# Optimization experiments

Measured on AMD Instinct MI355X. Metric: run time of the kernel, lower is better.

Reference implementation:

```python
"""Hybrid decoder trunk: DEPTH layers of parallel head groups (dilated sliding-window attention + HGRN2 gated linear recurrence), memory cross-attention and squared-ReLU MLP.

Inputs:  x (BATCH, SEQ, D_MODEL), mem (BATCH, N_MEM, D_MODEL), per-layer parameters stacked on a leading DEPTH axis.
Output:  (BATCH, SEQ, D_MODEL).
"""
import math
import jax, jax.numpy as jnp
from jax import lax
import numpy as np

D_MODEL = 1024
BATCH = 32
SEQ = 2048
DEPTH = 2

N_MEM = 256
EPS = 1e-6
NEG = -1e30
F_MIN = 1e-12
ATT_HEADS = 8
ATT_HEAD_DIM = 64
ATT_W = ATT_HEADS * ATT_HEAD_DIM
DILATED_PATTERNS = ((128, 1), (512, 4), (2048, 16))
BLK = 128
HG_HEADS = 4
HG_HEAD_DIM = 128
HG_W = HG_HEADS * HG_HEAD_DIM
HG_CHUNK = 32
MIX_W = ATT_W + HG_W
IN_W = 3 * ATT_W + 4 * HG_W
MEM_HEADS = 4
MEM_HEAD_DIM = D_MODEL // MEM_HEADS
D_FF = 4 * D_MODEL


def rms_norm(x, g):
    xf = x.astype(jnp.float32)
    y = xf * lax.rsqrt(jnp.mean(xf * xf, axis=-1, keepdims=True) + EPS)
    return (y * g.astype(jnp.float32)).astype(x.dtype)


def dilated_branch(q, k, v, window, dilation, slopes):
    """Causal dilated sliding window. q,k,v: (B,S,H,E) float32.
    Query t attends to t, t-d, t-2d, ... down to t-window. Keys are gathered by stride:
    positions with equal residue mod d form a subsequence on which the pattern is a
    banded window of window//d steps, swept in blocks of BLK queries (current + previous block of keys).
    Returns normalised output (B,S,H,E) and log-sum-exp (B,S,H)."""
    B_, S_, H_, E_ = q.shape
    steps = window // dilation
    L = S_ // dilation
    nb = -(-L // BLK)
    Lp = nb * BLK

    def split(t):
        t = t.reshape(B_, L, dilation, H_, E_).transpose(0, 2, 3, 1, 4)
        t = jnp.pad(t, ((0, 0), (0, 0), (0, 0), (0, Lp - L), (0, 0)))
        return t.reshape(B_, dilation, H_, nb, BLK, E_)

    def with_prev(t):
        prev = jnp.pad(t, ((0, 0), (0, 0), (0, 0), (1, 0), (0, 0), (0, 0)))[:, :, :, :-1]
        return jnp.concatenate([prev, t], axis=-2)

    qb = split(q)
    kx = with_prev(split(k))
    vx = with_prev(split(v))
    s = jnp.einsum('bdhnqe,bdhnke->bdhnqk', qb, kx) * (1.0 / math.sqrt(E_))
    qi = jnp.arange(BLK)[:, None]
    kj = jnp.arange(2 * BLK)[None, :]
    step = qi + BLK - kj
    blk = jnp.arange(nb)[:, None, None]
    valid = (step >= 0) & (step <= steps) & (blk * BLK + kj - BLK >= 0)
    bias = -slopes[:, None, None, None] * (step * dilation).astype(jnp.float32)[None, None]
    s = jnp.where(valid, s + bias, NEG)
    lse = jax.nn.logsumexp(s, axis=-1)
    p = jnp.where(valid, jnp.exp(s - lse[..., None]), 0.0)
    o = jnp.einsum('bdhnqk,bdhnke->bdhnqe', p, vx)
    o = o.reshape(B_, dilation, H_, Lp, E_)[:, :, :, :L].transpose(0, 3, 1, 2, 4).reshape(B_, S_, H_, E_)
    lse = lse.reshape(B_, dilation, H_, Lp)[..., :L].transpose(0, 3, 1, 2).reshape(B_, S_, H_)
    return o, lse


def hgrn2_recurrence(q, f_logit, i, lb):
    """HGRN2: f = lb + (1-lb) sigmoid(f_logit); S_t = diag(f_t) S_{t-1} + (1-f_t) i_t^T; o_t = S_t^T q_t.
    q, f_logit, i: (B,S,H,K); lb: (H,K). Chunkwise: exact intra-chunk pairwise decays, scan over chunks."""
    B_, S_, H_, K_ = q.shape
    q = jax.nn.silu(q.astype(jnp.float32))
    i = i.astype(jnp.float32)
    fl = f_logit.astype(jnp.float32)
    f = lb + (1.0 - lb) * jax.nn.sigmoid(fl)
    log_f = jnp.log(jnp.maximum(f, F_MIN))
    k = (1.0 - lb) * jax.nn.sigmoid(-fl)
    n = S_ // HG_CHUNK

    def chunks(t):
        return t.reshape(B_, n, HG_CHUNK, H_, K_).transpose(1, 0, 3, 2, 4)

    qc, kc, vc, gc = chunks(q), chunks(k), chunks(i), chunks(log_f)
    bc = jnp.cumsum(gc, axis=-2)
    causal = jnp.tril(jnp.ones((HG_CHUNK, HG_CHUNK), dtype=bool))[:, :, None]

    def step(state, inp):
        qt, kt, vt, bt = inp
        diff = bt[..., :, None, :] - bt[..., None, :, :]
        decay = jnp.where(causal, jnp.exp(jnp.where(causal, diff, 0.0)), 0.0)
        scores = jnp.einsum('bhtk,bhsk,bhtsk->bhts', qt, kt, decay)
        o = jnp.einsum('bhts,bhsv->bhtv', scores, vt) + jnp.einsum('bhtk,bhkv->bhtv', qt * jnp.exp(bt), state)
        b_last = bt[..., -1:, :]
        state = jnp.exp(b_last[..., 0, :])[..., None] * state + jnp.einsum('bhsk,bhsv->bhkv', kt * jnp.exp(b_last - bt), vt)
        return state, o

    state0 = jnp.zeros((B_, H_, K_, K_), jnp.float32)
    _, o = lax.scan(step, state0, (qc, kc, vc, bc))
    return o.transpose(1, 0, 3, 2, 4).reshape(B_, S_, H_, K_)


def setup_inputs(seed: int = 0) -> dict:
    key = jax.random.key(seed)
    ks = jax.random.split(key, 20)
    f32 = jnp.float32

    def w(k, shape, fan_in):
        return jax.random.normal(k, shape, f32) * fan_in ** -0.5

    def gain(k, shape):
        return 1.0 + 0.02 * jax.random.normal(k, shape, f32)

    return {
        "x": jax.random.normal(ks[0], (BATCH, SEQ, D_MODEL), f32),
        "mem": jax.random.normal(ks[1], (BATCH, N_MEM, D_MODEL), f32),
        "norm1_g": gain(ks[2], (DEPTH, D_MODEL)),
        "w_in": w(ks[3], (DEPTH, D_MODEL, IN_W), D_MODEL),
        "attn_qn_g": gain(ks[4], (DEPTH, ATT_HEAD_DIM)),
        "attn_kn_g": gain(ks[5], (DEPTH, ATT_HEAD_DIM)),
        "hg_lb": 0.1 * jax.random.normal(ks[6], (DEPTH, HG_W), f32),
        "hg_onorm_g": gain(ks[7], (DEPTH, HG_W)),
        "w_out": w(ks[8], (DEPTH, MIX_W, D_MODEL), MIX_W),
        "norm2_g": gain(ks[9], (DEPTH, D_MODEL)),
        "mem_norm_g": gain(ks[10], (DEPTH, D_MODEL)),
        "w_mq": w(ks[11], (DEPTH, D_MODEL, D_MODEL), D_MODEL),
        "w_mkv": w(ks[12], (DEPTH, D_MODEL, 2 * D_MODEL), D_MODEL),
        "mq_norm_g": gain(ks[13], (DEPTH, MEM_HEAD_DIM)),
        "mk_norm_g": gain(ks[14], (DEPTH, MEM_HEAD_DIM)),
        "w_mo": w(ks[15], (DEPTH, D_MODEL, D_MODEL), D_MODEL),
        "norm3_g": gain(ks[16], (DEPTH, D_MODEL)),
        "w_ff1": w(ks[17], (DEPTH, D_MODEL, D_FF), D_MODEL),
        "w_ff2": w(ks[18], (DEPTH, D_FF, D_MODEL), D_FF),
    }


def reference(x, mem, norm1_g, w_in, attn_qn_g, attn_kn_g, hg_lb, hg_onorm_g, w_out,
              norm2_g, mem_norm_g, w_mq, w_mkv, mq_norm_g, mk_norm_g, w_mo,
              norm3_g, w_ff1, w_ff2):
    B_, S_, _ = x.shape
    f32 = jnp.float32
    slopes = jnp.exp2(-8.0 / ATT_HEADS * jnp.arange(1, ATT_HEADS + 1, dtype=f32))
    p_lb = jax.nn.softmax(hg_lb.astype(f32), axis=0)
    lower_bounds = jnp.cumsum(p_lb, axis=0) - p_lb[0:1]
    cuts = np.cumsum([ATT_W, ATT_W, ATT_W, HG_W, HG_W, HG_W]).tolist()

    for l in range(DEPTH):
        h = rms_norm(x, norm1_g[l])
        z = h @ w_in[l]
        qa, ka, va, qh, fh, ih, gh = jnp.split(z, cuts, axis=-1)
        qa = rms_norm(qa.reshape(B_, S_, ATT_HEADS, ATT_HEAD_DIM), attn_qn_g[l]).astype(f32)
        ka = rms_norm(ka.reshape(B_, S_, ATT_HEADS, ATT_HEAD_DIM), attn_kn_g[l]).astype(f32)
        va = va.reshape(B_, S_, ATT_HEADS, ATT_HEAD_DIM).astype(f32)
        outs, lses = [], []
        for window, dilation in DILATED_PATTERNS:
            o_b, lse_b = dilated_branch(qa, ka, va, window, dilation, slopes)
            outs.append(o_b)
            lses.append(lse_b)
        wts = jax.nn.softmax(jnp.stack(lses, axis=0), axis=0)
        ya = jnp.sum(wts[..., None] * jnp.stack(outs, axis=0), axis=0).reshape(B_, S_, ATT_W)

        hs = (B_, S_, HG_HEADS, HG_HEAD_DIM)
        oh = hgrn2_recurrence(qh.reshape(hs), fh.reshape(hs), ih.reshape(hs),
                              lower_bounds[l].reshape(HG_HEADS, HG_HEAD_DIM))
        oh = rms_norm(oh, hg_onorm_g[l].reshape(HG_HEADS, HG_HEAD_DIM)).reshape(B_, S_, HG_W)
        yh = oh * jax.nn.silu(gh.astype(f32))

        y = jnp.concatenate([ya, yh], axis=-1).astype(x.dtype) @ w_out[l]
        x = x + y

        h = rms_norm(x, norm2_g[l])
        mn = rms_norm(mem, mem_norm_g[l])
        qm = rms_norm((h @ w_mq[l]).reshape(B_, S_, MEM_HEADS, MEM_HEAD_DIM), mq_norm_g[l]).astype(f32)
        km, vm = jnp.split(mn @ w_mkv[l], 2, axis=-1)
        km = rms_norm(km.reshape(B_, -1, MEM_HEADS, MEM_HEAD_DIM), mk_norm_g[l]).astype(f32)
        vm = vm.reshape(B_, -1, MEM_HEADS, MEM_HEAD_DIM).astype(f32)
        sm = jnp.einsum('bshe,bmhe->bhsm', qm, km) * (1.0 / math.sqrt(MEM_HEAD_DIM))
        pm = jax.nn.softmax(sm, axis=-1)
        om = jnp.einsum('bhsm,bmhe->bshe', pm, vm).reshape(B_, S_, D_MODEL)
        x = x + om.astype(x.dtype) @ w_mo[l]

        h = rms_norm(x, norm3_g[l])
        u = jnp.square(jax.nn.relu(h @ w_ff1[l]))
        x = x + u @ w_ff2[l]
    return x
```

## Files before the change

kernel.hip:

```cpp
#include <hip/hip_runtime.h>
#include <hip/hip_cooperative_groups.h>
#include <cstdio>
#include <cstdint>
namespace cg = cooperative_groups;
namespace pg8 {
#define PG8_LAS __attribute__((address_space(3)))
typedef unsigned short bf16_t;
typedef short bf16x8 __attribute__((ext_vector_type(8)));
typedef float f32x4 __attribute__((ext_vector_type(4)));
typedef unsigned u32x4 __attribute__((ext_vector_type(4)));
constexpr int BM = 256, BK = 64, HALF = 128, HTB = HALF * BK * 2  , STAGE_BYTES = 8 * HTB, NXCD = 8, WGM = 8;

__host__ __device__ __forceinline__ int lds_byte(int r, int c) { const int st = (r >> 4) * 2 + (c >> 5), rr = r & 15, cc = c & 31, ob = rr * 64 + cc * 2; return st * 1024 + (ob ^ (((ob >> 9) & 1) << 5)); }
__host__ __device__ __forceinline__ void stage_rc(int b, int& R, int& C) { const int st = b / 1024, sb = b % 1024, swz = sb ^ (((sb >> 9) & 1) << 5); R = (st >> 1) * 16 + swz / 64; C = (st & 1) * 32 + (swz % 64) / 2; }
__host__ __device__ __forceinline__ int perm32(int rho) { const int n = rho >> 4, i = rho & 15; return 8 * (i >> 2) + 4 * n + (i & 3); }

struct Unit { int pm, pn; };
struct Gemm { const bf16_t* A; const bf16_t* Bt; int M, N, K; };

struct StaticOrder {
    int nM, nN, nwg, G, c;
    __host__ __device__ void init(int M, int N, int G_, int c_) { nM = M / BM; nN = N / BM; nwg = nM * nN; G = G_; c = c_; }
    __host__ __device__ bool next(int i, Unit& u) const {
        const long L = (long)i * G + c; if (L >= nwg) return false;
// ... 198 lines not shown
#endif
#ifndef SKIP_ATTN
#define SKIP_ATTN 0
#endif
#ifndef SKIP_XATTN
#define SKIP_XATTN 0
#endif
struct Params { const float* in[19]; float* out; unsigned char* ws; };

__device__ __forceinline__ unsigned f2bf(float f) { unsigned u = __builtin_bit_cast(unsigned, f); return (u + 0x7fffu + ((u >> 16) & 1u)) >> 16; }
__device__ __forceinline__ unsigned pk2(float lo, float hi) { return pg8::cvt_pk_bf16(lo, hi); }
__device__ __forceinline__ float bflo(unsigned w) { return __builtin_bit_cast(float, w << 16); }
__device__ __forceinline__ float bfhi(unsigned w) { return __builtin_bit_cast(float, w & 0xffff0000u); }
__device__ __forceinline__ void unpack8(const u32x4 w, float (&f)[8]) {
    f[0] = bflo(w.x); f[1] = bfhi(w.x); f[2] = bflo(w.y); f[3] = bfhi(w.y); f[4] = bflo(w.z); f[5] = bfhi(w.z); f[6] = bflo(w.w); f[7] = bfhi(w.w);
}
__device__ __forceinline__ u32x4 pack8(const float (&f)[8]) { u32x4 w; w.x = pk2(f[0], f[1]); w.y = pk2(f[2], f[3]); w.z = pk2(f[4], f[5]); w.w = pk2(f[6], f[7]); return w; }
__device__ __forceinline__ float wave_sum(float v) {
#pragma unroll
    for (int o = 1; o < 64; o <<= 1) v += __shfl_xor(v, o);
    return v;
}
#define DPPF(v, ctrl) __builtin_bit_cast(float, __builtin_amdgcn_mov_dpp(__builtin_bit_cast(int, (v)), (ctrl), 0xF, 0xF, true))
__device__ __forceinline__ float sum8_dpp(float v) { v += DPPF(v, 0xB1); v += DPPF(v, 0x4E); v += DPPF(v, 0x141); return v; }
__device__ __forceinline__ float sum16_dpp(float v) { v = sum8_dpp(v); v += DPPF(v, 0x128); return v; }
#define MFMA16(a, b, c) __builtin_amdgcn_mfma_f32_16x16x32_bf16((a), (b), (c), 0, 0, 0)
#define LDS_WAIT() asm volatile("s_waitcnt lgkmcnt(0)" ::: "memory")
#define LDS_BARRIER() do { asm volatile("s_waitcnt lgkmcnt(0)" ::: "memory"); __builtin_amdgcn_s_barrier(); asm volatile("" ::: "memory"); } while (0)

__device__ __forceinline__ void transpose_item(const float* W, int K, int N, bf16_t* WT, LAS float* scr, int item, int lane, const float* g = nullptr) {
    const int nblk = N / 32, kb = item / nblk, nb = item % nblk, k0 = 64 * kb, n0 = 32 * nb;
#pragma unroll 8
    for (int i = 0; i < 32; ++i) { const int kk = 2 * i + (lane >> 5); scr[kk * 33 + (lane & 31)] = W[(size_t)(k0 + kk) * N + n0 + (lane & 31)] * (g ? g[k0 + kk] : 1.0f); }
    LDS_WAIT();
    const int c = lane & 7;
#pragma unroll
    for (int j = 0; j < 4; ++j) { const int n = (lane >> 3) + 8 * j; const LAS float* s = scr + (8 * c) * 33 + n;
        u32x4 o; o.x = pk2(s[0 * 33], s[1 * 33]); o.y = pk2(s[2 * 33], s[3 * 33]); o.z = pk2(s[4 * 33], s[5 * 33]); o.w = pk2(s[6 * 33], s[7 * 33]);
        *(u32x4*)(WT + (size_t)(n0 + n) * K + k0 + 8 * c) = o; }
    LDS_WAIT();
}
__device__ __forceinline__ void rms_row_1024(const float* xrow, const float* g, bf16_t* orow, int lane) {
    const f32x4* xr = (const f32x4*)xrow + lane; const f32x4* gr = (const f32x4*)g + lane;
    f32x4 v[4]; float s = 0.f;
#pragma unroll
    for (int j = 0; j < 4; ++j) { v[j] = xr[64 * j]; s += (v[j].x * v[j].x + v[j].y * v[j].y) + (v[j].z * v[j].z + v[j].w * v[j].w); }
    const float rstd = 1.0f / sqrtf(wave_sum(s) * (1.f / 1024.f) + EPS);
    u32x2* o8 = (u32x2*)orow + lane;
#pragma unroll
    for (int j = 0; j < 4; ++j) { const f32x4 gv = gr[64 * j]; u32x2 w; w.x = pk2(v[j].x * rstd * gv.x, v[j].y * rstd * gv.y); w.y = pk2(v[j].z * rstd * gv.z, v[j].w * rstd * gv.w); o8[64 * j] = w; }
}

__device__ __forceinline__ void prep_row_1024(const float* xrow, bf16_t* orow, float* ssp, int lane) {
    const f32x4* xr = (const f32x4*)xrow + lane;
    float s = 0.f; u32x2* o8 = (u32x2*)orow + lane;
#pragma unroll
    for (int j = 0; j < 4; ++j) { const f32x4 v = xr[64 * j]; s += (v.x * v.x + v.y * v.y) + (v.z * v.z + v.w * v.w);
        u32x2 w; w.x = pk2(v.x, v.y); w.y = pk2(v.z, v.w); o8[64 * j] = w; }
    s = wave_sum(s);
    if (lane == 0) *ssp = s;
}

struct AttnU { int b, h, p, d, r, n; };
__device__ __forceinline__ AttnU attn_decode(int u) {
    AttnU U; const int bh = u / 48, s48 = u % 48, idx = s48 & 15; U.b = bh >> 3; U.h = bh & 7; U.p = s48 >> 4;
    if (U.p == 0) { U.d = 1; U.r = 0; U.n = idx; } else if (U.p == 1) { U.d = 4; U.r = idx & 3; U.n = idx >> 2; } else { U.d = 16; U.r = idx; U.n = 0; }
    return U;
}
struct AttnRegs { u32x4 kw[4], vw[4], q0, q1; };
__device__ __forceinline__ void attn_load(AttnRegs& R, const bf16_t* Z, const AttnU& U, int tid) {
    const int wave = tid >> 6, lane = tid & 63, fr = lane & 15, fq = lane >> 4;
    const size_t rowbase = (size_t)U.b * SEQ;
#pragma unroll
    for (int it = 0; it < 4; ++it) {
        const int c = tid + 512 * it, row = c >> 3, ch = c & 7, lk = 128 * (U.n - 1) + row;
        R.kw[it] = (u32x4){0u, 0u, 0u, 0u}; R.vw[it] = (u32x4){0u, 0u, 0u, 0u};
        if (lk >= 0) { const bf16_t* zr = Z + (rowbase + (size_t)(lk * U.d + U.r)) * ZW + U.h * 64 + ch * 8; R.kw[it] = *(const u32x4*)(zr + 512); R.vw[it] = *(const u32x4*)(zr + 1024); }
    }
    const int qi = 16 * wave + fr, posq = (128 * U.n + qi) * U.d + U.r;
    const bf16_t* zq = Z + (rowbase + (size_t)posq) * ZW + U.h * 64;
    R.q0 = *(const u32x4*)(zq + fq * 8); R.q1 = *(const u32x4*)(zq + 32 + fq * 8);
}
__device__ __forceinline__ void attn_stage(LAS unsigned char* lds, const AttnRegs& R, const float* gq, const float* gk, int tid, bf16x8& Q0, bf16x8& Q1) {
    const int lane = tid & 63, fq = lane >> 4;
    LAS bf16_t* Ks = (LAS bf16_t*)lds; LAS bf16_t* Vt = (LAS bf16_t*)(lds + 36864);
#pragma unroll
    for (int it = 0; it < 4; ++it) {
        const int c = tid + 512 * it, row = c >> 3, ch = c & 7;
        const u32x4 vw = R.vw[it];
        float kf[8]; unpack8(R.kw[it], kf);
        float ss = 0.f;
#pragma unroll
        for (int e = 0; e < 8; ++e) ss += kf[e] * kf[e];
        ss = sum8_dpp(ss);
        const float rstd = __builtin_amdgcn_rsqf(ss * (1.f / 64.f) + EPS);
        const f32x4 g0 = *(const f32x4*)(gk + ch * 8), g1 = *(const f32x4*)(gk + ch * 8 + 4);
        kf[0] *= rstd * g0.x; kf[1] *= rstd * g0.y; kf[2] *= rstd * g0.z; kf[3] *= rstd * g0.w; kf[4] *= rstd * g1.x; kf[5] *= rstd * g1.y; kf[6] *= rstd * g1.z; kf[7] *= rstd * g1.w;
        *(LAS u32x4*)(Ks + row * 72 + ch * 8) = pack8(kf);
        LAS bf16_t* vt = Vt + (ch * 8) * 264 + 8 * ch + row;
        vt[0 * 264] = (bf16_t)(vw.x & 0xffffu); vt[1 * 264] = (bf16_t)(vw.x >> 16); vt[2 * 264] = (bf16_t)(vw.y & 0xffffu); vt[3 * 264] = (bf16_t)(vw.y >> 16);
        vt[4 * 264] = (bf16_t)(vw.z & 0xffffu); vt[5 * 264] = (bf16_t)(vw.z >> 16); vt[6 * 264] = (bf16_t)(vw.w & 0xffffu); vt[7 * 264] = (bf16_t)(vw.w >> 16);
    }
    float a[8], c[8]; unpack8(R.q0, a); unpack8(R.q1, c);
    float ss = 0.f;
#pragma unroll
    for (int e = 0; e < 8; ++e) ss += a[e] * a[e] + c[e] * c[e];
    ss += __shfl_xor(ss, 16); ss += __shfl_xor(ss, 32);
    const float sc = __builtin_amdgcn_rsqf(ss * (1.f / 64.f) + EPS) * (0.125f * LOG2E);
#pragma unroll
    for (int e = 0; e < 8; ++e) { a[e] *= sc * gq[fq * 8 + e]; c[e] *= sc * gq[32 + fq * 8 + e]; }
    Q0 = __builtin_bit_cast(bf16x8, pack8(a)); Q1 = __builtin_bit_cast(bf16x8, pack8(c));
}
__device__ __forceinline__ void attn_compute(LAS unsigned char* lds, const AttnU& U, const bf16x8 Q0, const bf16x8 Q1, bf16_t* OP, float* LSE, int tid) {
    const int wave = __builtin_amdgcn_readfirstlane(tid >> 6), lane = tid & 63, fr = lane & 15, fq = lane >> 4;
    const int b = U.b, h = U.h, p = U.p, d = U.d, r = U.r, n = U.n;
    LAS bf16_t* Ks = (LAS bf16_t*)lds;
    LAS bf16_t* Vt = (LAS bf16_t*)(lds + 36864);
    LAS bf16_t* Ps = (LAS bf16_t*)(lds + 70784) + wave * (16 * 168);
    const size_t rowbase = (size_t)b * SEQ;
    const int qi = 16 * wave + fr, posq = (128 * n + qi) * d + r;
    const int start = wave < 6 ? 16 * wave : 96, i0 = 16 * wave;
    const float slope2 = exp2f(-(float)(h + 1)) * (float)d * LOG2E;
    const float fbase = (float)(qi + 128 - start - 4 * fq);
    f32x4 S[10]; bool dead[10];
    float m = -1e30f;
#pragma unroll
    for (int t = 0; t < 10; ++t) {
        const int k0 = start + 16 * t;
        dead[t] = (k0 > i0 + 143) || (k0 + 15 < i0) || (n == 0 && k0 + 15 < 128);
        const bool full = (k0 >= i0 + 15) && (k0 + 15 <= i0 + 128) && (n > 0 || k0 >= 128);
        if (dead[t]) { S[t] = (f32x4){-1e30f, -1e30f, -1e30f, -1e30f}; }
        else {
            const LAS bf16_t* kp = Ks + (k0 + fr) * 72 + fq * 8;
            const bf16x8 a0 = *(const LAS bf16x8*)kp, a1 = *(const LAS bf16x8*)(kp + 32);
            f32x4 acc = (f32x4){0.f, 0.f, 0.f, 0.f};
            acc = MFMA16(a0, Q0, acc); acc = MFMA16(a1, Q1, acc);
            if (full) {
#pragma unroll
                for (int j = 0; j < 4; ++j) { const float v = acc[j] - slope2 * (fbase - (float)(16 * t + j)); acc[j] = v; m = fmaxf(m, v); }
            } else {
#pragma unroll
                for (int j = 0; j < 4; ++j) {
                    const int kj = k0 + 4 * fq + j, step = qi + 128 - kj, lk = 128 * (n - 1) + kj;
                    const bool valid = (step >= 0) && (step <= 128) && (lk >= 0);
                    const float v = valid ? acc[j] - slope2 * (float)step : -1e30f;
                    acc[j] = v; m = fmaxf(m, v);
                }
            }
            S[t] = acc;
        }
    }
    m = fmaxf(m, __shfl_xor(m, 16)); m = fmaxf(m, __shfl_xor(m, 32));
    float sum = 0.f;
#pragma unroll
    for (int t = 0; t < 10; ++t) {
        u32x2 w = (u32x2){0u, 0u};
        if (!dead[t]) {
            float pe[4];
#pragma unroll
            for (int j = 0; j < 4; ++j) { pe[j] = __builtin_amdgcn_exp2f(S[t][j] - m); sum += pe[j]; }
            w.x = pk2(pe[0], pe[1]); w.y = pk2(pe[2], pe[3]);
        }
        *(LAS u32x2*)(Ps + fr * 168 + 16 * t + 4 * fq) = w;
    }
    sum += __shfl_xor(sum, 16); sum += __shfl_xor(sum, 32);
    LDS_WAIT();
    f32x4 O[4];
#pragma unroll
    for (int dt = 0; dt < 4; ++dt) O[dt] = (f32x4){0.f, 0.f, 0.f, 0.f};
#pragma unroll
    for (int kc = 0; kc < 5; ++kc) {
        if (dead[2 * kc] && dead[2 * kc + 1]) continue;
        const bf16x8 pb = *(const LAS bf16x8*)(Ps + fr * 168 + 32 * kc + fq * 8);
#pragma unroll
        for (int dt = 0; dt < 4; ++dt) { const bf16x8 va = *(const LAS bf16x8*)(Vt + fr * 264 + 8 * (fr >> 3) + start + fq * 8 + dt * (16 * 264 + 16) + 32 * kc); O[dt] = MFMA16(va, pb, O[dt]); }
    }
    const float inv = __builtin_amdgcn_rcpf(sum);
    const size_t trow = rowbase + (size_t)posq;
    bf16_t* op = OP + ((size_t)p * T + trow) * 512 + h * 64 + 4 * fq;
#pragma unroll
    for (int dt = 0; dt < 4; ++dt) { u32x2 w; w.x = pk2(O[dt][0] * inv, O[dt][1] * inv); w.y = pk2(O[dt][2] * inv, O[dt][3] * inv); *(u32x2*)(op + 16 * dt) = w; }
    if (fq == 0) LSE[((size_t)p * T + trow) * 8 + h] = (m + __builtin_amdgcn_logf(sum)) * LN2;
}
constexpr int ATT_TK = 2;
__device__ __forceinline__ void attn_loop(LAS unsigned char* lds, const bf16_t* Z, bf16_t* OP, float* LSE, const float* gq, const float* gk, unsigned* ctr, int tid) {
    LAS int* sh = (LAS int*)(lds + LDS_BYTES - 64);
    __syncthreads();
    if (tid == 0) { const int a0 = (int)__hip_atomic_fetch_add(ctr, 1u, __ATOMIC_RELAXED, __HIP_MEMORY_SCOPE_AGENT), a1 = (int)__hip_atomic_fetch_add(ctr, 1u, __ATOMIC_RELAXED, __HIP_MEMORY_SCOPE_AGENT); sh[0] = a0; sh[1] = a1; }
    __syncthreads();
    int u_cur = ATT_TK * __builtin_amdgcn_readfirstlane(sh[0]), tk_nxt = __builtin_amdgcn_readfirstlane(sh[1]), tk_nn = 0;
    __syncthreads();
    AttnRegs R;
    if (u_cur < N_ATT_UNITS) { const AttnU U = attn_decode(u_cur); attn_load(R, Z, U, tid); }
    while (u_cur < N_ATT_UNITS) {
        const bool first = (u_cur % ATT_TK) == 0, last = (u_cur % ATT_TK) == ATT_TK - 1;
        const int u_nxt = last ? ATT_TK * tk_nxt : u_cur + 1;
        const AttnU U = attn_decode(u_cur);
        bf16x8 Q0, Q1;
        attn_stage(lds, R, gq, gk, tid, Q0, Q1);
        int nn = 0;
        if (first && tid == 0) nn = (int)__hip_atomic_fetch_add(ctr, 1u, __ATOMIC_RELAXED, __HIP_MEMORY_SCOPE_AGENT);
        if (u_nxt < N_ATT_UNITS) { const AttnU Un = attn_decode(u_nxt); attn_load(R, Z, Un, tid); }
        LDS_BARRIER();
        attn_compute(lds, U, Q0, Q1, OP, LSE, tid);
        if (first && tid == 0) sh[0] = nn;
        LDS_BARRIER();
        if (first) tk_nn = __builtin_amdgcn_readfirstlane(sh[0]);
        if (last) tk_nxt = tk_nn;
        u_cur = u_nxt;
    }
}

__device__ __forceinline__ void hgrn_unit(LAS unsigned char* lds, const bf16_t* Z, bf16_t* YM, const float* hg_lb, const float* gon, int layer, int u, int tid) {
    const int wave = __builtin_amdgcn_readfirstlane(tid >> 6), lane = tid & 63, fr = lane & 15, fq = lane >> 4;
    const int b = u >> 2, hh = u & 3, tt = tid >> 4, kg = (tid & 15) * 8;
    LAS float*  LG  = (LAS float*)lds;
    LAS bf16_t* QdS = (LAS bf16_t*)(lds + 16384);
    LAS bf16_t* KdS = (LAS bf16_t*)(lds + 25088);
    LAS bf16_t* QeS = (LAS bf16_t*)(lds + 33792);
    LAS bf16_t* KlT = (LAS bf16_t*)(lds + 42496);
    LAS bf16_t* iT  = (LAS bf16_t*)(lds + 52736);
    LAS bf16_t* ScS = (LAS bf16_t*)(lds + 62976);
    LAS bf16_t* StS = (LAS bf16_t*)(lds + 65536);
    LAS float*  DEC = (LAS float*)(lds + 100352);
    LAS float*  OS  = (LAS float*)(lds + 100864);
    LAS float*  LBS = (LAS float*)(lds + 117760);
    LAS float*  GOS = (LAS float*)(lds + 118272);
    if (tid < 128) { const int c = hh * 128 + tid; LBS[tid] = layer == 0 ? 0.f : 1.0f / (1.0f + __expf(hg_lb[c] - hg_lb[512 + c])); GOS[tid] = gon[c]; }
    for (int i = tid; i < 34816 / 4; i += 512) ((LAS unsigned*)(lds + 65536))[i] = 0u;
    f32x4 St[8];
#pragma unroll
    for (int kt = 0; kt < 8; ++kt) St[kt] = (f32x4){0.f, 0.f, 0.f, 0.f};
    __syncthreads();
    const bf16_t* zb = Z + ((size_t)b * SEQ) * ZW + hh * 128 + kg;
    u32x4 nq, nf, ni, ng;
    { const bf16_t* zr = zb + (size_t)tt * ZW; nq = *(const u32x4*)(zr + 1536); nf = *(const u32x4*)(zr + 2048); ni = *(const u32x4*)(zr + 2560); ng = *(const u32x4*)(zr + 3072); }
    for (int c = 0; c < 64; ++c) {
        const u32x4 cq = nq, cf = nf, ci = ni, cgt = ng;
        if (c + 1 < 64) { const bf16_t* zr = zb + (size_t)((c + 1) * 32 + tt) * ZW; nq = *(const u32x4*)(zr + 1536); nf = *(const u32x4*)(zr + 2048); ni = *(const u32x4*)(zr + 2560); ng = *(const u32x4*)(zr + 3072); }
        float qs[8], kk[8], bc[8];
        { float qv[8], fv[8]; unpack8(cq, qv); unpack8(cf, fv);
          const f32x4 lb0 = *(const LAS f32x4*)(LBS + kg), lb1 = *(const LAS f32x4*)(LBS + kg + 4);
          const float lbv[8] = {lb0.x, lb0.y, lb0.z, lb0.w, lb1.x, lb1.y, lb1.z, lb1.w};
#pragma unroll
          for (int e = 0; e < 8; ++e) {
              qs[e] = qv[e] * __builtin_amdgcn_rcpf(1.0f + __expf(-qv[e]));
              const float ef = __expf(-fv[e]), sg = __builtin_amdgcn_rcpf(1.0f + ef);
              const float f = lbv[e] + (1.0f - lbv[e]) * sg;
              float v = __logf(fmaxf(f, 1e-12f));
              kk[e] = (1.0f - lbv[e]) * ef * sg;
              const float x1 = __shfl_up(v, 16); if (fq >= 1) v += x1;
              const float x2 = __shfl_up(v, 32); if (fq >= 2) v += x2;
              bc[e] = v;
          } }
        if (fq == 3) { *(LAS f32x4*)(LG + wave * 128 + kg) = (f32x4){bc[0], bc[1], bc[2], bc[3]}; *(LAS f32x4*)(LG + wave * 128 + kg + 4) = (f32x4){bc[4], bc[5], bc[6], bc[7]}; }
        LDS_BARRIER();
        float bl[8], br[8];
#pragma unroll
        for (int e = 0; e < 8; ++e) { bl[e] = 0.f; br[e] = 0.f; }
#pragma unroll 1
        for (int w2 = 0; w2 < 8; ++w2) {
            const f32x4 v0 = *(const LAS f32x4*)(LG + w2 * 128 + kg), v1 = *(const LAS f32x4*)(LG + w2 * 128 + kg + 4);
            const float vv[8] = {v0.x, v0.y, v0.z, v0.w, v1.x, v1.y, v1.z, v1.w};
            const float inc = w2 < wave ? 1.f : 0.f;
#pragma unroll
            for (int e = 0; e < 8; ++e) { bl[e] += vv[e]; bc[e] += inc * vv[e]; }
            if (w2 == 3) {
#pragma unroll
                for (int e = 0; e < 8; ++e) br[e] = bl[e];
            }
        }
        {
            float qd[8], kd[8], qe[8], kl[8];
#pragma unroll
            for (int e = 0; e < 8; ++e) { qd[e] = qs[e] * __expf(bc[e] - br[e]); kd[e] = kk[e] * __expf(br[e] - bc[e]); qe[e] = qs[e] * __expf(bc[e]); kl[e] = kk[e] * __expf(bl[e] - bc[e]); }
            *(LAS u32x4*)(QdS + tt * 136 + kg) = pack8(qd);
            *(LAS u32x4*)(KdS + tt * 136 + kg) = pack8(kd);
            *(LAS u32x4*)(QeS + tt * 136 + kg) = pack8(qe);
            const u32x4 klw = pack8(kl);
            const int tsw = (((tt >> 3) ^ ((kg >> 3) & 3)) << 3) | (tt & 7);
            LAS bf16_t* kp = KlT + kg * 40 + tsw; LAS bf16_t* ip = iT + kg * 40 + tsw;
            kp[0 * 40] = (bf16_t)(klw.x & 0xffffu); kp[1 * 40] = (bf16_t)(klw.x >> 16); kp[2 * 40] = (bf16_t)(klw.y & 0xffffu); kp[3 * 40] = (bf16_t)(klw.y >> 16);
            kp[4 * 40] = (bf16_t)(klw.z & 0xffffu); kp[5 * 40] = (bf16_t)(klw.z >> 16); kp[6 * 40] = (bf16_t)(klw.w & 0xffffu); kp[7 * 40] = (bf16_t)(klw.w >> 16);
            ip[0 * 40] = (bf16_t)(ci.x & 0xffffu); ip[1 * 40] = (bf16_t)(ci.x >> 16); ip[2 * 40] = (bf16_t)(ci.y & 0xffffu); ip[3 * 40] = (bf16_t)(ci.y >> 16);
            ip[4 * 40] = (bf16_t)(ci.z & 0xffffu); ip[5 * 40] = (bf16_t)(ci.z >> 16); ip[6 * 40] = (bf16_t)(ci.w & 0xffffu); ip[7 * 40] = (bf16_t)(ci.w >> 16);
            if (tt == 0) { *(LAS f32x4*)(DEC + kg) = (f32x4){__expf(bl[0]), __expf(bl[1]), __expf(bl[2]), __expf(bl[3])}; *(LAS f32x4*)(DEC + kg + 4) = (f32x4){__expf(bl[4]), __expf(bl[5]), __expf(bl[6]), __expf(bl[7])}; }
        }
        LDS_BARRIER();
        if (wave < 4) {
            const int tr = wave >> 1, sc = wave & 1;
            f32x4 acc = (f32x4){0.f, 0.f, 0.f, 0.f};
#pragma unroll
            for (int ks = 0; ks < 4; ++ks) { const bf16x8 a = *(const LAS bf16x8*)(QdS + (16 * tr + fr) * 136 + 32 * ks + fq * 8), bb = *(const LAS bf16x8*)(KdS + (16 * sc + fr) * 136 + 32 * ks + fq * 8); acc = MFMA16(a, bb, acc); }
#pragma unroll
            for (int j = 0; j < 4; ++j) { const int t = 16 * tr + 4 * fq + j, s = 16 * sc + fr; ScS[t * 40 + s] = (bf16_t)f2bf(s <= t ? acc[j] : 0.f); }
        }
        f32x4 o0 = (f32x4){0.f, 0.f, 0.f, 0.f}, o1 = (f32x4){0.f, 0.f, 0.f, 0.f};
#pragma unroll
        for (int ks = 0; ks < 4; ++ks) {
            const bf16x8 bb = *(const LAS bf16x8*)(StS + (16 * wave + fr) * 136 + 32 * ks + fq * 8);
            const bf16x8 a0 = *(const LAS bf16x8*)(QeS + fr * 136 + 32 * ks + fq * 8), a1 = *(const LAS bf16x8*)(QeS + (16 + fr) * 136 + 32 * ks + fq * 8);
            o0 = MFMA16(a0, bb, o0); o1 = MFMA16(a1, bb, o1);
        }
        LDS_BARRIER();
        {
            const bf16x8 bb = *(const LAS bf16x8*)(iT + (16 * wave + fr) * 40 + ((fq ^ (((16 * wave + fr) >> 3) & 3)) << 3));
            const bf16x8 a0 = *(const LAS bf16x8*)(ScS + fr * 40 + fq * 8), a1 = *(const LAS bf16x8*)(ScS + (16 + fr) * 40 + fq * 8);
            o0 = MFMA16(a0, bb, o0); o1 = MFMA16(a1, bb, o1);
#pragma unroll
            for (int j = 0; j < 4; ++j) { OS[(4 * fq + j) * 132 + 16 * wave + fr] = o0[j]; OS[(16 + 4 * fq + j) * 132 + 16 * wave + fr] = o1[j]; }
#pragma unroll
            for (int kt = 0; kt < 8; ++kt) {
                const bf16x8 a = *(const LAS bf16x8*)(KlT + (16 * kt + fr) * 40 + ((fq ^ (((16 * kt + fr) >> 3) & 3)) << 3));
                const f32x4 dec = *(const LAS f32x4*)(DEC + 16 * kt + 4 * fq);
                f32x4 sv = St[kt] * dec; sv = MFMA16(a, bb, sv); St[kt] = sv;
                u32x2 w; w.x = pk2(sv[0], sv[1]); w.y = pk2(sv[2], sv[3]);
                *(LAS u32x2*)(StS + (16 * wave + fr) * 136 + 16 * kt + 4 * fq) = w;
            }
        }
        LDS_BARRIER();
        {
            const f32x4 x0 = *(const LAS f32x4*)(OS + tt * 132 + kg), x1 = *(const LAS f32x4*)(OS + tt * 132 + kg + 4);
            float ov[8] = {x0.x, x0.y, x0.z, x0.w, x1.x, x1.y, x1.z, x1.w};
            float ss = 0.f;
#pragma unroll
            for (int e = 0; e < 8; ++e) ss += ov[e] * ov[e];
            ss = sum16_dpp(ss);
            const float rstd = __builtin_amdgcn_rsqf(ss * (1.f / 128.f) + EPS);
            float gv[8]; unpack8(cgt, gv);
            const f32x4 go0 = *(const LAS f32x4*)(GOS + kg), go1 = *(const LAS f32x4*)(GOS + kg + 4);
            const float gov[8] = {go0.x, go0.y, go0.z, go0.w, go1.x, go1.y, go1.z, go1.w};
#pragma unroll
            for (int e = 0; e < 8; ++e) ov[e] = ov[e] * rstd * gov[e] * (gv[e] * __builtin_amdgcn_rcpf(1.0f + __expf(-gv[e])));
            *(u32x4*)(YM + ((size_t)b * SEQ + c * 32 + tt) * 1024 + 512 + hh * 128 + kg) = pack8(ov);
        }
    }
    __syncthreads();
}

__device__ __forceinline__ void xattn_ld(u32x4 (&pre)[8], const bf16_t* src, int tid) {
#pragma unroll
    for (int it = 0; it < 8; ++it) { const int c = tid + 512 * it, row = c >> 5, ch = c & 31; pre[it] = *(const u32x4*)(src + row * 256 + ch * 8); }
}
__device__ __forceinline__ void xattn_st(LAS bf16_t* dst, const u32x4 (&pre)[8], int tid) {
    int t_ = tid; asm volatile("" : "+v"(t_));
    LAS bf16_t* p = dst + (t_ >> 5) * 264 + (t_ & 31) * 8;
#pragma unroll
    for (int it = 0; it < 8; ++it) *(LAS u32x4*)(p + it * (16 * 264)) = pre[it];
}
__device__ __forceinline__ void xattn_q_frags(bf16x8 (&Q)[8], const bf16_t* qp, const float* gmq, int fq) {
    u32x4 qw[8]; float ss = 0.f;
#pragma unroll
    for (int ks = 0; ks < 8; ++ks) { qw[ks] = *(const u32x4*)(qp + 32 * ks); float f[8]; unpack8(qw[ks], f);
#pragma unroll
        for (int e = 0; e < 8; ++e) ss += f[e] * f[e]; }
    ss += __shfl_xor(ss, 16); ss += __shfl_xor(ss, 32);
    const float sc = __builtin_amdgcn_rsqf(ss * (1.f / 256.f) + EPS) * (0.0625f * LOG2E);
#pragma unroll
    for (int ks = 0; ks < 8; ++ks) { float f[8]; unpack8(qw[ks], f); const f32x4 g0 = *(const f32x4*)(gmq + 32 * ks + fq * 8), g1 = *(const f32x4*)(gmq + 32 * ks + fq * 8 + 4);
        f[0] *= sc * g0.x; f[1] *= sc * g0.y; f[2] *= sc * g0.z; f[3] *= sc * g0.w; f[4] *= sc * g1.x; f[5] *= sc * g1.y; f[6] *= sc * g1.z; f[7] *= sc * g1.w;
        Q[ks] = __builtin_bit_cast(bf16x8, pack8(f)); }
}
// ... 316 lines not shown
```

Baseline: 5.649 ms.

## Double-buffer attention LDS staging and keep softmax probabilities in registers

The attention work loop now uses two LDS images, so the next unit is staged into the alternate buffer while the current one is computed. This cuts the per-unit barriers from two to one and prefetches a unit further ahead. The old fixed pairing of two units per atomic ticket is replaced by one ticket per unit. The probabilities P are also packed straight into registers for the PV MFMA, so the LDS write, wait and reload are gone, but V is now read as two 8-byte loads instead of one 16-byte load. The cost is twice the attention LDS footprint and more live registers.

```diff
diff --git a/kernel.hip b/kernel.hip
--- a/kernel.hip
+++ b/kernel.hip
@@ -374,6 +374,7 @@
     }
     m = fmaxf(m, __shfl_xor(m, 16)); m = fmaxf(m, __shfl_xor(m, 32));
     float sum = 0.f;
+    u32x2 pw[10];
 #pragma unroll
     for (int t = 0; t < 10; ++t) {
         u32x2 w = (u32x2){0u, 0u};
@@ -383,19 +384,24 @@
             for (int j = 0; j < 4; ++j) { pe[j] = __builtin_amdgcn_exp2f(S[t][j] - m); sum += pe[j]; }
             w.x = pk2(pe[0], pe[1]); w.y = pk2(pe[2], pe[3]);
         }
-        *(LAS u32x2*)(Ps + fr * 168 + 16 * t + 4 * fq) = w;
+        pw[t] = w;
     }
     sum += __shfl_xor(sum, 16); sum += __shfl_xor(sum, 32);
-    LDS_WAIT();
     f32x4 O[4];
 #pragma unroll
     for (int dt = 0; dt < 4; ++dt) O[dt] = (f32x4){0.f, 0.f, 0.f, 0.f};
 #pragma unroll
     for (int kc = 0; kc < 5; ++kc) {
         if (dead[2 * kc] && dead[2 * kc + 1]) continue;
-        const bf16x8 pb = *(const LAS bf16x8*)(Ps + fr * 168 + 32 * kc + fq * 8);
-#pragma unroll
-        for (int dt = 0; dt < 4; ++dt) { const bf16x8 va = *(const LAS bf16x8*)(Vt + fr * 264 + 8 * (fr >> 3) + start + fq * 8 + dt * (16 * 264 + 16) + 32 * kc); O[dt] = MFMA16(va, pb, O[dt]); }
+        const u32x4 pq = (u32x4){pw[2 * kc].x, pw[2 * kc].y, pw[2 * kc + 1].x, pw[2 * kc + 1].y};
+        const bf16x8 pb = __builtin_bit_cast(bf16x8, pq);
+#pragma unroll
+        for (int dt = 0; dt < 4; ++dt) {
+            const LAS bf16_t* vp = Vt + fr * 264 + 8 * (fr >> 3) + start + 4 * fq + dt * (16 * 264 + 16) + 32 * kc;
+            const u32x2 lo = *(const LAS u32x2*)vp, hi = *(const LAS u32x2*)(vp + 16);
+            const u32x4 vw = (u32x4){lo.x, lo.y, hi.x, hi.y};
+            O[dt] = MFMA16(__builtin_bit_cast(bf16x8, vw), pb, O[dt]);
+        }
     }
     const float inv = __builtin_amdgcn_rcpf(sum);
     const size_t trow = rowbase + (size_t)posq;
@@ -404,32 +410,34 @@
     for (int dt = 0; dt < 4; ++dt) { u32x2 w; w.x = pk2(O[dt][0] * inv, O[dt][1] * inv); w.y = pk2(O[dt][2] * inv, O[dt][3] * inv); *(u32x2*)(op + 16 * dt) = w; }
     if (fq == 0) LSE[((size_t)p * T + trow) * 8 + h] = (m + __builtin_amdgcn_logf(sum)) * LN2;
 }
-constexpr int ATT_TK = 2;
+constexpr int ATT_IMG = 70784;
 __device__ __forceinline__ void attn_loop(LAS unsigned char* lds, const bf16_t* Z, bf16_t* OP, float* LSE, const float* gq, const float* gk, unsigned* ctr, int tid) {
     LAS int* sh = (LAS int*)(lds + LDS_BYTES - 64);
     __syncthreads();
-    if (tid == 0) { const int a0 = (int)__hip_atomic_fetch_add(ctr, 1u, __ATOMIC_RELAXED, __HIP_MEMORY_SCOPE_AGENT), a1 = (int)__hip_atomic_fetch_add(ctr, 1u, __ATOMIC_RELAXED, __HIP_MEMORY_SCOPE_AGENT); sh[0] = a0; sh[1] = a1; }
+    if (tid == 0) {
+        const int a0 = (int)__hip_atomic_fetch_add(ctr, 1u, __ATOMIC_RELAXED, __HIP_MEMORY_SCOPE_AGENT), a1 = (int)__hip_atomic_fetch_add(ctr, 1u, __ATOMIC_RELAXED, __HIP_MEMORY_SCOPE_AGENT), a2 = (int)__hip_atomic_fetch_add(ctr, 1u, __ATOMIC_RELAXED, __HIP_MEMORY_SCOPE_AGENT);
+        sh[0] = a0; sh[1] = a1; sh[2] = a2;
+    }
     __syncthreads();
-    int u_cur = ATT_TK * __builtin_amdgcn_readfirstlane(sh[0]), tk_nxt = __builtin_amdgcn_readfirstlane(sh[1]), tk_nn = 0;
+    int u0 = __builtin_amdgcn_readfirstlane(sh[0]), u1 = __builtin_amdgcn_readfirstlane(sh[1]), u2 = __builtin_amdgcn_readfirstlane(sh[2]);
     __syncthreads();
+    if (u0 >= N_ATT_UNITS) return;
     AttnRegs R;
-    if (u_cur < N_ATT_UNITS) { const AttnU U = attn_decode(u_cur); attn_load(R, Z, U, tid); }
-    while (u_cur < N_ATT_UNITS) {
-        const bool first = (u_cur % ATT_TK) == 0, last = (u_cur % ATT_TK) == ATT_TK - 1;
-        const int u_nxt = last ? ATT_TK * tk_nxt : u_cur + 1;
-        const AttnU U = attn_decode(u_cur);
-        bf16x8 Q0, Q1;
-        attn_stage(lds, R, gq, gk, tid, Q0, Q1);
+    bf16x8 Qc0, Qc1;
+    { const AttnU U = attn_decode(u0); attn_load(R, Z, U, tid); attn_stage(lds, R, gq, gk, tid, Qc0, Qc1); }
+    if (u1 < N_ATT_UNITS) { const AttnU U = attn_decode(u1); attn_load(R, Z, U, tid); }
+    LDS_BARRIER();
+    int bsel = 0;
+    while (u0 < N_ATT_UNITS) {
         int nn = 0;
-        if (first && tid == 0) nn = (int)__hip_atomic_fetch_add(ctr, 1u, __ATOMIC_RELAXED, __HIP_MEMORY_SCOPE_AGENT);
-        if (u_nxt < N_ATT_UNITS) { const AttnU Un = attn_decode(u_nxt); attn_load(R, Z, Un, tid); }
+        if (tid == 0) nn = (int)__hip_atomic_fetch_add(ctr, 1u, __ATOMIC_RELAXED, __HIP_MEMORY_SCOPE_AGENT);
+        { const AttnU U = attn_decode(u0); attn_compute(lds + bsel * ATT_IMG, U, Qc0, Qc1, OP, LSE, tid); }
+        bf16x8 Qn0 = Qc0, Qn1 = Qc1;
+        if (u1 < N_ATT_UNITS) attn_stage(lds + (bsel ^ 1) * ATT_IMG, R, gq, gk, tid, Qn0, Qn1);
+        if (u2 < N_ATT_UNITS) { const AttnU U = attn_decode(u2); attn_load(R, Z, U, tid); }
+        if (tid == 0) sh[4 + bsel] = nn;
         LDS_BARRIER();
-        attn_compute(lds, U, Q0, Q1, OP, LSE, tid);
-        if (first && tid == 0) sh[0] = nn;
-        LDS_BARRIER();
-        if (first) tk_nn = __builtin_amdgcn_readfirstlane(sh[0]);
-        if (last) tk_nxt = tk_nn;
-        u_cur = u_nxt;
+        u0 = u1; u1 = u2; u2 = __builtin_amdgcn_readfirstlane(sh[4 + bsel]); Qc0 = Qn0; Qc1 = Qn1; bsel ^= 1;
     }
 }
 
```

Measured after the change: 5.641 ms. About the same (-0.1%).
